# Kernel tuning notes

Measured on AMD Instinct MI355X. Metric: run time of the kernel, lower is better.

The kernel has to match this reference:

```python
"""Hybrid bidirectional encoder block (Hymba-style parallel head groups).

One layer:  h = RMSNorm(x);  [q|k|v|u] = h @ W_in  (one combined input projection)
  head group A (half the mixing width, 8 heads x 64): 2-D neighbourhood attention over the
      token grid (row = t // 64, col = t % 64), window min(8, ROWS) x 16 clamped inside the grid,
      per-head QK RMS-norm, learned per-head relative-position bias over the 2-D offset.
  head group B (other half, 4 channel groups x 128): multi-scale centred mean pooling
      (windows 2/4/8/16, cumulative-sum form, border windows average valid positions only)
      minus the token, per-group linear map, learned per-channel scale.
  x = x + concat(A, B) @ W_out;   x = x + SwiGLU(RMSNorm(x)).
Inputs: x (BATCH, SEQ, D_MODEL) float32 plus per-layer parameters stacked on a leading DEPTH axis.
Output: (BATCH, SEQ, D_MODEL).
"""
import jax, jax.numpy as jnp
from jax import lax

D_MODEL = 1024
BATCH = 16
SEQ = 4096
DEPTH = 1

GRID_W = 64
NA_WIDTH = D_MODEL // 2
NA_HEADS = 8
NA_HEAD_DIM = NA_WIDTH // NA_HEADS
WIN_ROWS_MAX = 8
WIN_COLS = 16
POOL_WIDTH = D_MODEL - NA_WIDTH
POOL_WINDOWS = (2, 4, 8, 16)
POOL_GROUPS = len(POOL_WINDOWS)
POOL_GROUP_DIM = POOL_WIDTH // POOL_GROUPS
MIX_WIDTH = NA_WIDTH + POOL_WIDTH
IN_WIDTH = 3 * NA_WIDTH + POOL_WIDTH
D_FF = -(-8 * D_MODEL // (3 * 256)) * 256
EPS = 1e-6


def rms_norm(x, g):
    xf = x.astype(jnp.float32)
    y = xf * lax.rsqrt(jnp.mean(xf * xf, axis=-1, keepdims=True) + EPS)
    return (y * g.astype(jnp.float32)).astype(x.dtype)


def neighbourhood_attention(q, k, v, rpb):
    B, T, H, Dh = q.shape
    rows = T // GRID_W
    wr = min(WIN_ROWS_MAX, rows)
    q = q.reshape(B, rows, GRID_W, H, Dh)
    k = k.reshape(B, rows, GRID_W, H, Dh)
    v = v.reshape(B, rows, GRID_W, H, Dh)
    row_start = jnp.clip(jnp.arange(rows) - wr // 2, 0, rows - wr)
    cols = jnp.arange(GRID_W)
    col_idx = jnp.clip(cols - WIN_COLS // 2, 0, GRID_W - WIN_COLS)[:, None] + jnp.arange(WIN_COLS)
    col_rel = col_idx - cols[:, None] + (WIN_COLS - 1)
    rpb_cols = rpb.astype(jnp.float32)[:, :, col_rel]
    scale = Dh ** -0.5

    def one_row(r):
        rs = row_start[r]
        kb = lax.dynamic_slice_in_dim(k, rs, wr, axis=1)
        vb = lax.dynamic_slice_in_dim(v, rs, wr, axis=1)
        kg = kb[:, :, col_idx]
        vg = vb[:, :, col_idx]
        qr = lax.dynamic_index_in_dim(q, r, axis=1, keepdims=False)
        row_rel = rs + jnp.arange(wr) - r + (WIN_ROWS_MAX - 1)
        bias = jnp.transpose(rpb_cols[:, row_rel], (0, 2, 1, 3))
        s = jnp.einsum('bqhd,bwqkhd->bhqwk', qr, kg,
                       preferred_element_type=jnp.float32) * scale + bias[None]
        p = jax.nn.softmax(s.reshape(B, H, GRID_W, wr * WIN_COLS), axis=-1)
        p = p.reshape(B, H, GRID_W, wr, WIN_COLS).astype(v.dtype)
        return jnp.einsum('bhqwk,bwqkhd->bqhd', p, vg)

    out = lax.map(one_row, jnp.arange(rows))
    return jnp.moveaxis(out, 0, 1).reshape(B, T, H * Dh)


def multiscale_pool(u, w_pool, pool_scale):
    B, T, C = u.shape
    uf = u.astype(jnp.float32)
    csum = jnp.concatenate([jnp.zeros((B, 1, C), jnp.float32), jnp.cumsum(uf, axis=1)], axis=1)
    t = jnp.arange(T)
    outs = []
    for g, w in enumerate(POOL_WINDOWS):
        sl = slice(g * POOL_GROUP_DIM, (g + 1) * POOL_GROUP_DIM)
        lo = jnp.clip(t - w // 2, 0, T)
        hi = jnp.clip(t + w // 2, 0, T)
        cg = csum[:, :, sl]
        mean = (cg[:, hi] - cg[:, lo]) / (hi - lo).astype(jnp.float32)[:, None]
        outs.append(mean - uf[:, :, sl])
    d = jnp.stack(outs, axis=2).astype(u.dtype)
    y = jnp.einsum('btgc,gcd->btgd', d, w_pool).reshape(B, T, C)
    return y * pool_scale


def setup_inputs(seed: int = 0) -> dict:
    key = jax.random.key(seed)
    ks = jax.random.split(key, 14)
    f32 = jnp.float32
    nrm = lambda k, shape, fan_in: jax.random.normal(k, shape, f32) * fan_in ** -0.5
    gain = lambda k, shape: 1.0 + 0.02 * jax.random.normal(k, shape, f32)
    return {
        "x": jax.random.normal(ks[0], (BATCH, SEQ, D_MODEL), f32),
        "norm1_g": gain(ks[1], (DEPTH, D_MODEL)),
        "w_in": nrm(ks[2], (DEPTH, D_MODEL, IN_WIDTH), D_MODEL),
        "q_norm_g": gain(ks[3], (DEPTH, NA_HEAD_DIM)),
        "k_norm_g": gain(ks[4], (DEPTH, NA_HEAD_DIM)),
        "rpb": 0.1 * jax.random.normal(ks[5], (DEPTH, NA_HEADS, 2 * WIN_ROWS_MAX - 1, 2 * WIN_COLS - 1), f32),
        "w_pool": nrm(ks[6], (DEPTH, POOL_GROUPS, POOL_GROUP_DIM, POOL_GROUP_DIM), POOL_GROUP_DIM),
        "pool_scale": gain(ks[7], (DEPTH, POOL_WIDTH)),
        "w_out": nrm(ks[8], (DEPTH, MIX_WIDTH, D_MODEL), MIX_WIDTH),
        "norm2_g": gain(ks[9], (DEPTH, D_MODEL)),
        "w_gate": nrm(ks[10], (DEPTH, D_MODEL, D_FF), D_MODEL),
        "w_up": nrm(ks[11], (DEPTH, D_MODEL, D_FF), D_MODEL),
        "w_down": nrm(ks[12], (DEPTH, D_FF, D_MODEL), D_FF),
    }


def reference(x, norm1_g, w_in, q_norm_g, k_norm_g, rpb, w_pool, pool_scale, w_out,
              norm2_g, w_gate, w_up, w_down):
    B, T, _ = x.shape
    for l in range(DEPTH):
        h = rms_norm(x, norm1_g[l])
        proj = h @ w_in[l]
        q = proj[..., :NA_WIDTH].reshape(B, T, NA_HEADS, NA_HEAD_DIM)
        k = proj[..., NA_WIDTH:2 * NA_WIDTH].reshape(B, T, NA_HEADS, NA_HEAD_DIM)
        v = proj[..., 2 * NA_WIDTH:3 * NA_WIDTH].reshape(B, T, NA_HEADS, NA_HEAD_DIM)
        u = proj[..., 3 * NA_WIDTH:]
        q = rms_norm(q, q_norm_g[l])
        k = rms_norm(k, k_norm_g[l])
        a = neighbourhood_attention(q, k, v, rpb[l])
        p = multiscale_pool(u, w_pool[l], pool_scale[l])
        x = x + jnp.concatenate([a, p], axis=-1) @ w_out[l]
        h2 = rms_norm(x, norm2_g[l])
        x = x + (jax.nn.silu(h2 @ w_gate[l]) * (h2 @ w_up[l])) @ w_down[l]
    return x
```

## Files before the change

### kernel.hip

```cpp
#include <hip/hip_runtime.h>
#include <cstdio>
#include <cstdint>

#define LAS __attribute__((address_space(3)))
#define GAS __attribute__((address_space(1)))
typedef unsigned short bf16_t;
typedef short bf16x8 __attribute__((ext_vector_type(8)));
typedef short s16x4 __attribute__((ext_vector_type(4)));
typedef float f32x4 __attribute__((ext_vector_type(4)));
typedef float f32x2 __attribute__((ext_vector_type(2)));
typedef unsigned u32x4 __attribute__((ext_vector_type(4)));
typedef unsigned u32x2 __attribute__((ext_vector_type(2)));

constexpr int BATCH = 16, SEQ = 4096, D = 1024, M = BATCH * SEQ;
constexpr int NA = 512, NHEAD = 8, HD = 64, NIN = 2048, FF = 2816, NGU = 2 * FF;
constexpr float EPS = 1e-6f;
constexpr float LOG2E = 1.4426950408889634f;

__device__ __forceinline__ unsigned cvt_pk_bf16(float lo, float hi) { unsigned r; asm volatile("v_cvt_pk_bf16_f32 %0, %1, %2" : "=v"(r) : "v"(lo), "v"(hi)); return r; }

namespace pg8 {
constexpr int BM = 256, BK = 64, HALF = 128, HTB = HALF * BK * 2, STAGE_BYTES = 8 * HTB, NXCD = 8, WGM = 8;

__host__ __device__ __forceinline__ int lds_byte(int r, int c) { const int st = (r >> 4) * 2 + (c >> 5), rr = r & 15, cc = c & 31, ob = rr * 64 + cc * 2; return st * 1024 + (ob ^ (((ob >> 9) & 1) << 5)); }
// ... 164 lines not shown
            asm volatile("" ::: "memory"); }
#undef ED_LOAD
    }
};

template <class Epi, class Sched, bool ALIGN_EPI = false, bool SP2 = false>
__device__ __forceinline__ void gemm_phase(LAS unsigned char* lds, const Gemm g, const Sched& S, const Epi& E) {
    const int tid = threadIdx.x, wid = __builtin_amdgcn_readfirstlane(tid >> 6), lane = tid & 63, wr = wid >> 2, wc = wid & 3, fr = lane & 15, fq = lane >> 4;
    const int K = g.K, nt = K / BK;
    unsigned voffA[2], voffB[2];
#pragma unroll
    for (int i = 0; i < 2; ++i) { int R, C; stage_rc(tid * 16 + i * 8192, R, C); const int Rb = Epi::PERM ? ((R & ~31) + perm32(R & 31)) : R;
        voffA[i] = (unsigned)(R * K + C) * 2u; voffB[i] = (unsigned)(Rb * K + C) * 2u; }
    const size_t kstep = (size_t)(BK * 2);
    const size_t hstep = (size_t)HALF * K * 2;
    const size_t tstep = 2 * hstep;
    const unsigned ldsw = (unsigned)wid * 1024u;
    const int aoff = lds_byte(wr * 64 + fr, fq * 8), boff = lds_byte(wc * 32 + fr, fq * 8);
#define PG8_SA(b, h) (((b) * 2 + (h)) * HTB)
#define PG8_SB(b, h) ((4 + (b) * 2 + (h)) * HTB)
#define PG8_STAGE(bufoff, gbase, voff) do { _Pragma("unroll") for (int _i = 0; _i < 2; ++_i) \
        __builtin_amdgcn_global_load_lds((const unsigned*)((const char*)(gbase) + (voff)[_i]), (LAS unsigned*)(lds + (bufoff) + ldsw + _i * 8192), 16, 0, 0); } while (0)
#define PG8_LDA(dst, b, h) do { _Pragma("unroll") for (int m = 0; m < 4; ++m) _Pragma("unroll") for (int k = 0; k < 2; ++k) dst[m][k] = *(const LAS bf16x8*)(lds + PG8_SA(b, h) + aoff + m * 2048 + k * 1024); } while (0)
#define PG8_LDB(dst, b, h) do { _Pragma("unroll") for (int n = 0; n < 2; ++n) _Pragma("unroll") for (int k = 0; k < 2; ++k) dst[n][k] = *(const LAS bf16x8*)(lds + PG8_SB(b, h) + boff + n * 2048 + k * 1024); } while (0)
#define PG8_MMA(ai, bj, At, Bt) do { __builtin_amdgcn_s_setprio(1); _Pragma("unroll") for (int m = 0; m < 4; ++m) _Pragma("unroll") for (int n = 0; n < 2; ++n) _Pragma("unroll") for (int k = 0; k < 2; ++k) \
        acc[ai][bj][m][n] = __builtin_amdgcn_mfma_f32_16x16x32_bf16(Bt[n][k], At[m][k], acc[ai][bj][m][n], 0, 0, 0); __builtin_amdgcn_s_setprio(0); } while (0)
#define PG8_WAIT_V(n) asm volatile("s_waitcnt vmcnt(" #n ")" ::: "memory")
#define PG8_WAIT_L(n) asm volatile("s_waitcnt lgkmcnt(" #n ")" ::: "memory")
#define PG8_BAR __builtin_amdgcn_s_barrier()
#define PG8_SCHED __builtin_amdgcn_sched_barrier(0)
    Unit cur, nxt; int ui = 0;
    if (!S.next(0, cur)) return;
    f32x4 acc[2][2][4][2];
#pragma unroll
    for (int a = 0; a < 2; ++a)
#pragma unroll
        for (int b = 0; b < 2; ++b)
#pragma unroll
            for (int m = 0; m < 4; ++m)
#pragma unroll
                for (int n = 0; n < 2; ++n) acc[a][b][m][n] = (f32x4){0.f, 0.f, 0.f, 0.f};
    bf16x8 At[4][2], B0[2][2], B1[2][2];
    const char* cA = (const char*)g.A + (size_t)cur.pm * tstep; const char* cB = (const char*)g.Bt + (size_t)cur.pn * tstep;
    S.a_ready(cur);
    if constexpr (SP2) {
        PG8_STAGE(PG8_SB(0, 0), cB, voffB); PG8_STAGE(PG8_SB(0, 1), cB + hstep, voffB); PG8_STAGE(PG8_SA(0, 0), cA, voffA); PG8_STAGE(PG8_SA(0, 1), cA + hstep, voffA);
        if (wr == 1) PG8_BAR;
        PG8_WAIT_V(2); PG8_BAR;
        PG8_STAGE(PG8_SB(1, 0), cB + kstep, voffB); PG8_STAGE(PG8_SA(1, 0), cA + kstep, voffA); PG8_STAGE(PG8_SB(1, 1), cB + hstep + kstep, voffB);
        PG8_WAIT_V(6); PG8_BAR;
    } else {
        PG8_STAGE(PG8_SB(0, 0), cB, voffB); PG8_STAGE(PG8_SA(0, 0), cA, voffA); PG8_STAGE(PG8_SB(0, 1), cB + hstep, voffB); PG8_STAGE(PG8_SA(0, 1), cA + hstep, voffA);
        if (wr == 1) PG8_BAR;
        PG8_WAIT_V(4); PG8_BAR;
        PG8_STAGE(PG8_SB(1, 0), cB + kstep, voffB); PG8_STAGE(PG8_SA(1, 0), cA + kstep, voffA); PG8_STAGE(PG8_SB(1, 1), cB + hstep + kstep, voffB);
        PG8_WAIT_V(6); PG8_BAR;
    }
    for (;;) {
        const bool has_next = S.next(ui + 1, nxt);
        const char* nA = has_next ? (const char*)g.A + (size_t)nxt.pm * tstep : cA; const char* nB = has_next ? (const char*)g.Bt + (size_t)nxt.pn * tstep : cB;
        for (int t = 0; t < nt; t += 2) {
            const bool last = (t == nt - 2);
            const char* a1 = cA + (size_t)(t + 1) * kstep;
            const char* a2 = last ? nA : cA + (size_t)(t + 2) * kstep; const char* b2 = last ? nB : cB + (size_t)(t + 2) * kstep;
            const char* a3 = a2 + kstep; const char* b3 = b2 + kstep;
            if (last && has_next) S.a_ready(nxt);
            if constexpr (SP2) {
            PG8_LDB(B0, 0, 0); PG8_LDB(B1, 0, 1); PG8_SCHED; PG8_LDA(At, 0, 0); PG8_STAGE(PG8_SA(1, 1), a1 + hstep, voffA);
            PG8_WAIT_V(8); PG8_WAIT_L(0); PG8_BAR; PG8_MMA(0, 0, At, B0); PG8_MMA(0, 1, At, B1); PG8_BAR; PG8_SCHED;
            PG8_LDA(At, 0, 1); PG8_STAGE(PG8_SB(0, 0), b2, voffB); PG8_STAGE(PG8_SB(0, 1), b2 + hstep, voffB); PG8_STAGE(PG8_SA(0, 0), a2, voffA);
            PG8_WAIT_V(8); PG8_WAIT_L(0); PG8_BAR; PG8_MMA(1, 0, At, B0); PG8_MMA(1, 1, At, B1); PG8_BAR; PG8_SCHED;
            PG8_LDB(B0, 1, 0); PG8_LDB(B1, 1, 1); PG8_SCHED; PG8_LDA(At, 1, 0); PG8_STAGE(PG8_SA(0, 1), a2 + hstep, voffA);
            PG8_WAIT_V(8); PG8_WAIT_L(0); PG8_BAR; PG8_MMA(0, 0, At, B0); PG8_MMA(0, 1, At, B1); PG8_BAR; PG8_SCHED;
            PG8_LDA(At, 1, 1); PG8_STAGE(PG8_SB(1, 0), b3, voffB); PG8_STAGE(PG8_SB(1, 1), b3 + hstep, voffB); PG8_STAGE(PG8_SA(1, 0), a3, voffA);
            PG8_WAIT_V(8); PG8_WAIT_L(0); PG8_BAR; PG8_MMA(1, 0, At, B0); PG8_MMA(1, 1, At, B1); PG8_BAR; PG8_SCHED;
            } else {
            PG8_LDB(B0, 0, 0); PG8_SCHED; PG8_LDA(At, 0, 0); PG8_STAGE(PG8_SA(1, 1), a1 + hstep, voffA);
            PG8_WAIT_L(8); PG8_BAR; PG8_WAIT_L(0); PG8_MMA(0, 0, At, B0); PG8_BAR; PG8_SCHED;
            PG8_LDB(B1, 0, 1); PG8_STAGE(PG8_SB(0, 0), b2, voffB);
            PG8_BAR; PG8_WAIT_L(0); PG8_MMA(0, 1, At, B1); PG8_BAR;
            PG8_LDA(At, 0, 1); PG8_STAGE(PG8_SA(0, 0), a2, voffA);
            PG8_BAR; PG8_WAIT_L(0); PG8_MMA(1, 0, At, B0); PG8_BAR; PG8_SCHED;
            PG8_STAGE(PG8_SB(0, 1), b2 + hstep, voffB);
            PG8_WAIT_V(6); PG8_BAR; PG8_MMA(1, 1, At, B1); PG8_BAR;
            PG8_LDB(B0, 1, 0); PG8_SCHED; PG8_LDA(At, 1, 0); PG8_STAGE(PG8_SA(0, 1), a2 + hstep, voffA);
            PG8_WAIT_L(8); PG8_BAR; PG8_WAIT_L(0); PG8_MMA(0, 0, At, B0); PG8_BAR; PG8_SCHED;
            PG8_LDB(B1, 1, 1); PG8_STAGE(PG8_SB(1, 0), b3, voffB);
            PG8_BAR; PG8_WAIT_L(0); PG8_MMA(0, 1, At, B1); PG8_BAR;
            PG8_LDA(At, 1, 1); PG8_STAGE(PG8_SA(1, 0), a3, voffA);
            PG8_BAR; PG8_WAIT_L(0); PG8_MMA(1, 0, At, B0); PG8_BAR; PG8_SCHED;
            PG8_STAGE(PG8_SB(1, 1), b3 + hstep, voffB);
            PG8_WAIT_V(6); PG8_BAR; PG8_MMA(1, 1, At, B1); PG8_BAR;
            }
        }
        if constexpr (ALIGN_EPI) { if (wr == 0) PG8_BAR; }
        if constexpr (!Epi::AFTER_DRAIN) { E(acc, cur, wr, wc, fr, fq); S.done(cur); }
        if (!has_next) break;
#pragma unroll
        for (int a = 0; a < 2; ++a)
#pragma unroll
            for (int b = 0; b < 2; ++b)
#pragma unroll
                for (int m = 0; m < 4; ++m)
#pragma unroll
                    for (int n = 0; n < 2; ++n) acc[a][b][m][n] = (f32x4){0.f, 0.f, 0.f, 0.f};
        cur = nxt; cA = nA; cB = nB; ++ui;
        if constexpr (ALIGN_EPI) { if (wr == 1) PG8_BAR; }
    }
    PG8_WAIT_V(0);
    if constexpr (!ALIGN_EPI) { if (wr == 0) PG8_BAR; }
    PG8_BAR;
#undef PG8_SA
#undef PG8_SB
#undef PG8_STAGE
#undef PG8_LDA
#undef PG8_LDB
#undef PG8_MMA
#undef PG8_WAIT_V
#undef PG8_WAIT_L
#undef PG8_BAR
#undef PG8_SCHED
}
}

constexpr int NWAVES = 8;
#ifndef MK_N_LAUNCHES
#define MK_N_LAUNCHES 1
#endif
constexpr int N_LAUNCHES = MK_N_LAUNCHES;
constexpr int PER_PHASE = 6;
#ifndef PG8_SP2
#define PG8_SP2 true
#endif

constexpr size_t MiB = 1u << 20;
constexpr size_t WS_CTL = 0, CTL_ZERO_BYTES = 1 * MiB;
constexpr size_t WS_WIN = 2 * MiB;
constexpr size_t WS_WOUT = 6 * MiB;
constexpr size_t WS_WGU = 8 * MiB;
constexpr size_t WS_WDN = 20 * MiB;
constexpr size_t WS_XN = 32 * MiB;
constexpr size_t WS_QKVZ = 160 * MiB;
constexpr size_t WS_ACT = 416 * MiB;
constexpr size_t WS_XB = 768 * MiB;
constexpr size_t WS_END = 896 * MiB;
static_assert(WS_WGU + (size_t)NGU * D * 2 <= WS_WDN && WS_WDN + (size_t)D * FF * 2 <= WS_XN && WS_ACT + (size_t)M * FF * 2 <= WS_END, "d_ws map");
constexpr int CW_BAR = 4096;
constexpr int CW_SS = 65536;
static_assert((size_t)(CW_SS + 2 * M) * 4 <= CTL_ZERO_BYTES, "ss, rrow inside the control region");

constexpr int RING_OFF = 0, RING_BYTES = 131072;
constexpr int LDSCTL_OFF = 157696, MISC_OFF = LDSCTL_OFF + 320;
constexpr int LDS_GAIN_OFF = LDSCTL_OFF + 512;
constexpr int LDS_BYTES = 163840;

typedef GAS unsigned gu32;
#define RLX_AGENT __ATOMIC_RELAXED, __HIP_MEMORY_SCOPE_AGENT
#define LDS_WAIT() asm volatile("s_waitcnt lgkmcnt(0)" ::: "memory")
__device__ __forceinline__ unsigned f2bf(float f) { unsigned u = __builtin_bit_cast(unsigned, f); return (u + 0x7fffu + ((u >> 16) & 1u)) >> 16; }
__device__ __forceinline__ unsigned pk2(float lo, float hi) { return f2bf(lo) | (f2bf(hi) << 16); }
__device__ __forceinline__ float bflo(unsigned w) { return __builtin_bit_cast(float, w << 16); }
__device__ __forceinline__ float bfhi(unsigned w) { return __builtin_bit_cast(float, w & 0xffff0000u); }

#define XB_TMO      128
#define XB_XCNT(j)  (256  + 64 * (j))
#define XB_XSUB(j)  (1280 + 64 * (j))
#define XB_XGEN(j)  (2304 + 64 * (j))
#define XB_TOP      3328
#define XB_TOPGEN   3392
#define XCD_BAR_WORDS 3456
#define XB_SPIN_CAP (1u << 18)

__device__ __forceinline__ unsigned xb_ld(unsigned* p)              { return __hip_atomic_load(p, __ATOMIC_RELAXED, __HIP_MEMORY_SCOPE_AGENT); }
__device__ __forceinline__ unsigned xb_add(unsigned* p, unsigned v) { return __hip_atomic_fetch_add(p, v, __ATOMIC_RELAXED, __HIP_MEMORY_SCOPE_AGENT); }
__device__ __forceinline__ unsigned xb_xcc_id() { return (unsigned)__builtin_amdgcn_s_getreg((3 << 11) | 20) & 0xFu; }
#define XB_SPIN(cond, bar) do { unsigned _sp = 0; while (cond) { __builtin_amdgcn_s_sleep(1); \
    if ((++_sp & 255u) == 0u) { if (xb_ld(&(bar)[XB_TMO])) break; if (_sp > XB_SPIN_CAP) { atomicAdd(&(bar)[XB_TMO], 1u); break; } } } } while (0)

struct XcdBarrier { unsigned* bar; unsigned x; volatile LAS unsigned* st; };

__device__ __forceinline__ XcdBarrier xcd_barrier_post(unsigned* bar, volatile LAS unsigned* st) {
    XcdBarrier b; b.bar = bar; b.x = xb_xcc_id(); b.st = st;
    if (threadIdx.x == 0) (void)xb_add(&bar[XB_XCNT(b.x)], 1u);
    return b;
}
__device__ __forceinline__ void xcd_barrier_complete(unsigned* bar, unsigned x, unsigned& nloc, unsigned& nx) {
    const unsigned G = gridDim.x * gridDim.y * gridDim.z;
    unsigned sum, cnt, mine, sp = 0u;
    for (;;) {
        sum = 0u; cnt = 0u; mine = 0u;
#pragma unroll
        for (unsigned j = 0; j < 16; ++j) { const unsigned c = xb_ld(&bar[XB_XCNT(j)]); sum += c; cnt += (c > 0u) ? 1u : 0u; mine = (j == x) ? c : mine; }
        if (sum == G) break;
        __builtin_amdgcn_s_sleep(1);
        if ((++sp & 255u) == 0u) { if (xb_ld(&bar[XB_TMO])) break; if (sp > XB_SPIN_CAP) { atomicAdd(&bar[XB_TMO], 1u); break; } }
    }
    nloc = mine > 0u ? mine : 1u; nx = cnt > 0u ? cnt : 1u;
}
__device__ __forceinline__ void xcd_barrier(const XcdBarrier& b) {
    asm volatile("s_waitcnt vmcnt(0)" ::: "memory");
    __syncthreads();
    if (threadIdx.x == 0) {
        unsigned* bar = b.bar;
        __builtin_amdgcn_s_waitcnt(0);
        unsigned nloc = b.st[0], nx = b.st[1];
        if (nloc == 0u) { xcd_barrier_complete(bar, b.x, nloc, nx); b.st[0] = nloc; b.st[1] = nx; }
        const unsigned old = xb_add(&bar[XB_XSUB(b.x)], 1u);
        const unsigned gen = old / nloc;
        if (old + 1u == (gen + 1u) * nloc) {
            __builtin_amdgcn_fence(__ATOMIC_RELEASE, "agent");
            asm volatile("s_waitcnt vmcnt(0)" ::: "memory");
            const unsigned og = xb_add(&bar[XB_TOP], 1u);
            const unsigned tg = og / nx;
            if (og + 1u == (tg + 1u) * nx) xb_add(&bar[XB_TOPGEN], 1u);
            else XB_SPIN(xb_ld(&bar[XB_TOPGEN]) == tg, bar);
            __builtin_amdgcn_fence(__ATOMIC_ACQUIRE, "agent");
            xb_add(&bar[XB_XGEN(b.x)], 1u);
            asm volatile("s_waitcnt vmcnt(0)" ::: "memory");
        } else {
            XB_SPIN(xb_ld(&bar[XB_XGEN(b.x)]) == gen, bar);
            __builtin_amdgcn_fence(__ATOMIC_ACQUIRE, "agent");
            asm volatile("s_waitcnt vmcnt(0)" ::: "memory");
        }
    }
    __syncthreads();
}

struct Frame {
    LAS unsigned char* lds;
    volatile LAS unsigned* MISC;
    gu32* ctl;
    int tid, lane, wave;
    int vcu, G;
    const float *x, *g1, *w_in, *gq, *gk, *rpb, *w_pool, *pscale, *w_out, *g2, *w_gate, *w_up, *w_down;
    float* out;
    bf16_t *Win_t, *Wout_t, *Wgu_t, *Wdn_t;
    bf16_t *XN, *QKVZ, *XB, *ACT;
    float* ss; float* rrow; bf16_t* MIX;
};

__device__ __forceinline__ float wave_sum(float v) {
#pragma unroll
    for (int o = 1; o < 64; o <<= 1) v += __shfl_xor(v, o);
    return v;
}

__device__ __forceinline__ void p0_tile_out(bf16_t* WT, int K, int drow0, int k0, LAS float* scr, int lane) {
    LDS_WAIT(); asm volatile("" ::: "memory");
    const int c = lane & 7;
#pragma unroll
    for (int j = 0; j < 4; ++j) { const int n = (lane >> 3) + 8 * j; const LAS float* s = scr + (8 * c) * 33 + n;
        u32x4 o; o.x = pk2(s[0 * 33], s[1 * 33]); o.y = pk2(s[2 * 33], s[3 * 33]); o.z = pk2(s[4 * 33], s[5 * 33]); o.w = pk2(s[6 * 33], s[7 * 33]);
        *(GAS u32x4*)(WT + (size_t)(drow0 + n) * K + k0 + 8 * c) = o; }
    LDS_WAIT(); asm volatile("" ::: "memory");
}
__device__ __forceinline__ void p0_transpose_item(const float* W, int ldw, int K, int k0, int n0, const float* gkv, bf16_t* WT, int drow0, LAS float* scr, int lane) {
#pragma unroll
    for (int i = 0; i < 32; ++i) { const int kk = 2 * i + (lane >> 5); float v = W[(size_t)(k0 + kk) * ldw + n0 + (lane & 31)]; if (gkv) v *= gkv[k0 + kk]; scr[kk * 33 + (lane & 31)] = v; }
    p0_tile_out(WT, K, drow0, k0, scr, lane);
}
__device__ __forceinline__ void p0_fold_item(const float* w_in, const float* w_pool, const float* pscale, int k0, int n0z, bf16_t* WT, int drow0, int lane) {
    const int n = lane & 31, kh = lane >> 5, g = n0z >> 7, d = (n0z & 127) + n;
    float acc[4] = {0.f, 0.f, 0.f, 0.f};
    const float* wrow = w_in + (size_t)(k0 + 4 * kh) * NIN + 3 * NA + 128 * g;
    const float* wp = w_pool + (size_t)g * 128 * 128 + d;
#pragma unroll 8
    for (int c4 = 0; c4 < 32; ++c4) {
        const float p0 = wp[(4 * c4 + 0) * 128], p1 = wp[(4 * c4 + 1) * 128], p2 = wp[(4 * c4 + 2) * 128], p3 = wp[(4 * c4 + 3) * 128];
#pragma unroll
        for (int i = 0; i < 4; ++i) { const f32x4 w = *(const f32x4*)(wrow + (size_t)i * NIN + 4 * c4); acc[i] += (w[0] * p0 + w[1] * p1) + (w[2] * p2 + w[3] * p3); }
    }
    const float ps = pscale[n0z + n];
    float hi[4];
#pragma unroll
    for (int i = 0; i < 4; ++i) { acc[i] *= ps; hi[i] = __shfl(acc[i], (lane + 32) & 63); }
    if (lane < 32) { u32x4 o; o.x = pk2(acc[0], acc[1]); o.y = pk2(acc[2], acc[3]); o.z = pk2(hi[0], hi[1]); o.w = pk2(hi[2], hi[3]);
        *(GAS u32x4*)(WT + (size_t)(drow0 + n) * D + k0) = o; }
}
__device__ __forceinline__ int win_drow(int n0) { const int pn = n0 >> 8, c = n0 & 255; return 256 * pn + 128 * ((c >> 5) & 1) + 32 * (c >> 6); }

template <int R> __device__ __forceinline__ void rms_rows(const float* x, const f32x4 (&gg)[4], bf16_t* XN, float* rrow, int m0, int lane) {
    f32x4 v[R][4]; float s[R];
#pragma unroll
    for (int r = 0; r < R; ++r) { const GAS f32x4* xr = (const GAS f32x4*)(x + (size_t)(m0 + r) * D) + lane;
#pragma unroll
        for (int j = 0; j < 4; ++j) v[r][j] = xr[64 * j]; }
#pragma unroll
    for (int r = 0; r < R; ++r) { float a = 0.f;
#pragma unroll
        for (int j = 0; j < 4; ++j) a += (v[r][j].x * v[r][j].x + v[r][j].y * v[r][j].y) + (v[r][j].z * v[r][j].z + v[r][j].w * v[r][j].w);
        s[r] = a; }
#pragma unroll
    for (int o = 1; o < 64; o <<= 1) {
#pragma unroll
        for (int r = 0; r < R; ++r) s[r] += __shfl_xor(s[r], o); }
#pragma unroll
    for (int r = 0; r < R; ++r) { const float ms = s[r] * (1.f / D) + EPS, rstd = __builtin_amdgcn_rsqf(ms);
        if (lane == 0) rrow[m0 + r] = ms * rstd;
        GAS unsigned long long* o8 = (GAS unsigned long long*)(XN + (size_t)(m0 + r) * D) + lane;
#pragma unroll
        for (int j = 0; j < 4; ++j) o8[64 * j] = (unsigned long long)pk2(v[r][j].x * rstd * gg[j].x, v[r][j].y * rstd * gg[j].y) | ((unsigned long long)pk2(v[r][j].z * rstd * gg[j].z, v[r][j].w * rstd * gg[j].w) << 32); }
}

__device__ __forceinline__ void p0_prologue(Frame& F) {
    LAS float* scr = (LAS float*)(F.lds + RING_OFF + F.wave * 16384);
    if (F.wave >= 4) {
        const int gw = F.vcu * 4 + (F.wave - 4), NGW = F.G * 4;
        constexpr int KB = D / 64;
        constexpr int I_QKV = KB * (3 * NA / 32), I_O = KB * (D / 32), I_G = KB * (FF / 32), I_DN = (FF / 64) * (D / 32);
        constexpr int NITEMS = I_QKV + I_O + 2 * I_G + I_DN;
        for (int it = gw; it < (D / 8) * (NA / 32); it += NGW) { const int nb = it & 15, kb = it >> 4; p0_fold_item(F.w_in, F.w_pool, F.pscale, 8 * kb, 32 * nb, F.Win_t, win_drow(3 * NA + 32 * nb), F.lane); }
        for (int it = gw; it < NITEMS; it += NGW) {
            int r = it;
            if (r < I_QKV) { const int nb = r % (3 * NA / 32), kb = r / (3 * NA / 32); p0_transpose_item(F.w_in, NIN, D, 64 * kb, 32 * nb, nullptr, F.Win_t, win_drow(32 * nb), scr, F.lane); continue; } r -= I_QKV;
            if (r < I_O) { const int nb = r % (D / 32), kb = r / (D / 32); p0_transpose_item(F.w_out, D, D, 64 * kb, 32 * nb, nullptr, F.Wout_t, 32 * nb, scr, F.lane); continue; } r -= I_O;
            if (r < 2 * I_G) { const int up = r >= I_G; if (up) r -= I_G; const int nb = r % (FF / 32), kb = r / (FF / 32), n0 = 32 * nb;
                p0_transpose_item(up ? F.w_up : F.w_gate, FF, D, 64 * kb, n0, F.g2, F.Wgu_t, 256 * (n0 >> 7) + (n0 & 127) + 128 * up, scr, F.lane); continue; } r -= 2 * I_G;
            { const int nb = r % (D / 32), kb = r / (D / 32); p0_transpose_item(F.w_down, D, FF, 64 * kb, 32 * nb, nullptr, F.Wdn_t, 32 * nb, scr, F.lane); }
        }
    }
    f32x4 gg[4];
#pragma unroll
    for (int j = 0; j < 4; ++j) gg[j] = *((const f32x4*)F.g1 + F.lane + 64 * j);
    const int RPW = (M + F.G - 1) / F.G, rbeg = F.vcu * RPW, rend = (rbeg + RPW) < M ? (rbeg + RPW) : M, nb8 = (rend - rbeg) / 8;
    volatile LAS unsigned* tick = F.MISC + 16;
    for (;;) {
        unsigned t = 0; if (F.lane == 0) t = __hip_atomic_fetch_add((LAS unsigned*)tick, 1u, __ATOMIC_RELAXED, __HIP_MEMORY_SCOPE_WORKGROUP);
        t = __builtin_amdgcn_readfirstlane(t);
        if ((int)t >= nb8) break;
        rms_rows<8>(F.x, gg, F.XN, F.rrow, rbeg + 8 * (int)t, F.lane);
    }
    if (F.wave == 0) for (int m = rbeg + 8 * nb8; m < rend; ++m) rms_rows<1>(F.x, gg, F.XN, F.rrow, m, F.lane);
}

constexpr int AT_IMG = 15 * 40 * 128;
constexpr int AT_A = 0;
constexpr int AT_B = AT_IMG;
constexpr int AT_TAB = 2 * AT_IMG;
static_assert(AT_TAB + 15 * 64 * 4 <= LDSCTL_OFF, "attention LDS map");
__device__ __forceinline__ int rs_of(int r) { int v = r - 4; v = v < 0 ? 0 : v; return v > 56 ? 56 : v; }

struct AttnUnit { int b, h, jh, r0, krow_lo, nrows; };
__device__ __forceinline__ AttnUnit attn_decode(int un) {
    AttnUnit u; const int bh = un >> 4, rc = (un >> 1) & 7; u.jh = un & 1; u.b = bh >> 3; u.h = bh & 7;
    u.r0 = 8 * rc; u.krow_lo = rs_of(u.r0); u.nrows = rs_of(u.r0 + 7) + 8 - u.krow_lo;
    return u;
}
__device__ __forceinline__ void glds16(const void* gsrc, unsigned lds_dst) { unsigned keep;
    asm volatile("s_mov_b32 %0, m0\n\ts_mov_b32 m0, %2\n\ts_nop 0\n\tglobal_load_lds_dwordx4 %1, off\n\ts_mov_b32 m0, %0" : "=&s"(keep) : "v"(gsrc), "s"(lds_dst) : "memory"); }
#define ATT_WAIT_BAR() do { asm volatile("s_waitcnt vmcnt(0) lgkmcnt(0)" ::: "memory"); __builtin_amdgcn_s_barrier(); asm volatile("" ::: "memory"); } while (0)
template <int KIND> __device__ __forceinline__ void attn_dma(unsigned dst, const bf16_t* src, const AttnUnit& u, int wid, int lane) {
    const int np = u.nrows * 5;
    const char* base = (const char*)(src + ((size_t)(u.b * NHEAD + u.h) * SEQ + u.krow_lo * 64 + 24 * u.jh) * HD);
#pragma unroll
    for (int it = 0; it < 10; ++it) {
        const int pi = it * 8 + wid;
        if (pi < np) {
            const int w = (pi * 205) >> 10, p = pi - 5 * w, c = 8 * p + (lane >> 3);
            const int sw = (KIND == 0) ? (((c >> 1) & 1) | (((c >> 3) & 3) << 1)) : ((((c >> 1) & 1) << 1) | (((c >> 3) & 1) << 2));
            const int ch = (lane & 7) ^ sw;
            const char* gp = base + (w * 64 + c) * (HD * 2) + ch * 16;
            glds16(gp, (unsigned)__builtin_amdgcn_readfirstlane(dst + pi * 1024));
        }
    }
}

__device__ __forceinline__ void p2_attention(Frame& F, const bf16_t* Qg, const bf16_t* Kg, const bf16_t* Vg, bf16_t* MIX) {
    const int lane = F.lane, wid = F.wave;
    LAS unsigned char* lds = F.lds;
    const unsigned lds0 = (unsigned)(size_t)F.lds;
    const int q = lane & 15, g = lane >> 4;
    constexpr int NUNITS = BATCH * NHEAD * 16, UW = 8;
    for (int uidx = F.vcu * UW; uidx < NUNITS; uidx += F.G * UW) {
        const int h = (uidx >> 4) & 7;
        __syncthreads();
        {   LAS float* tab = (LAS float*)(lds + AT_TAB);
            for (int i = F.tid; i < 15 * 64; i += NWAVES * 64) { const int rr = i >> 6, cc = (i & 63) - 16; tab[i] = (cc >= 0 && cc < 31) ? F.rpb[h * 465 + rr * 31 + cc] * LOG2E : 0.f; } }
        AttnUnit u = attn_decode(uidx);
        attn_dma<0>(lds0 + AT_A, Kg, u, wid, lane);
        bf16x8 qf[2][2];
#pragma unroll
        for (int jb = 0; jb < 2; ++jb) { const bf16_t* qp = Qg + ((size_t)(u.b * NHEAD + u.h) * SEQ + (u.r0 + wid) * 64 + 32 * u.jh + 16 * jb + q) * HD + 8 * g; qf[jb][0] = *(const bf16x8*)qp; qf[jb][1] = *(const bf16x8*)(qp + 32); }
        ATT_WAIT_BAR();
        for (int ui = 0; ui < UW; ++ui) {
            asm volatile("" : "+v"(qf[0][0]), "+v"(qf[0][1]), "+v"(qf[1][0]), "+v"(qf[1][1]));
            attn_dma<1>(lds0 + AT_B, Vg, u, wid, lane);
            const int r = u.r0 + wid, rs = rs_of(r), wbase = rs - u.krow_lo;
            u32x4 pw[2][8]; float il[2];
#pragma unroll
            for (int jb = 0; jb < 2; ++jb) {
                const int o = 8 * jb, kcol0 = 24 * u.jh + o, cq = 32 * u.jh + 16 * jb + q;
                int cs = cq - 8; cs = cs < 0 ? 0 : cs; cs = cs > 48 ? 48 : cs;
                f32x4 sc[8][2];
                {
                    const int fk = ((q >> 1) & 1) | (((jb + (q >> 2)) & 3) << 1), x0 = g ^ fk;
                    const LAS unsigned char* ka = lds + AT_A + (wbase * 40 + o + 8 * (q >> 2) + (q & 3)) * 128;
                    const LAS unsigned char* k0p = ka + x0 * 16;
                    const LAS unsigned char* k1p = ka + (x0 ^ 4) * 16;
#pragma unroll
                    for (int wl = 0; wl < 8; ++wl)
#pragma unroll
                        for (int blk = 0; blk < 2; ++blk) {
                            const bf16x8 k0 = *(const LAS bf16x8*)(k0p + wl * 5120 + blk * 512), k1 = *(const LAS bf16x8*)(k1p + wl * 5120 + blk * 512);
                            f32x4 a = (f32x4){0.f, 0.f, 0.f, 0.f};
                            a = __builtin_amdgcn_mfma_f32_16x16x32_bf16(k0, qf[jb][0], a, 0, 0, 0);
                            a = __builtin_amdgcn_mfma_f32_16x16x32_bf16(k1, qf[jb][1], a, 0, 0, 0);
                            sc[wl][blk] = a;
                        }
                }
                const LAS float* tab = (const LAS float*)(lds + AT_TAB) + (rs - r + 7) * 64 + 16 + (kcol0 - cq + 15) + 8 * g;
                const int voff = kcol0 + 8 * g - cs;
                float mx = -INFINITY;
#pragma unroll
                for (int wl = 0; wl < 8; ++wl)
#pragma unroll
                    for (int blk = 0; blk < 2; ++blk)
#pragma unroll
                        for (int e = 0; e < 4; ++e) {
                            const int ep = 4 * blk + e;
                            float s_ = sc[wl][blk][e] + tab[wl * 64 + ep];
                            s_ = ((unsigned)(voff + ep) < 16u) ? s_ : -INFINITY;
                            sc[wl][blk][e] = s_; mx = fmaxf(mx, s_);
                        }
                mx = fmaxf(mx, __shfl_xor(mx, 16)); mx = fmaxf(mx, __shfl_xor(mx, 32));
                float l = 0.f;
#pragma unroll
                for (int wl = 0; wl < 8; ++wl) {
                    float p[8];
#pragma unroll
                    for (int blk = 0; blk < 2; ++blk)
#pragma unroll
                        for (int e = 0; e < 4; ++e) { p[4 * blk + e] = __builtin_amdgcn_exp2f(sc[wl][blk][e] - mx); l += p[4 * blk + e]; }
                    pw[jb][wl].x = cvt_pk_bf16(p[0], p[1]); pw[jb][wl].y = cvt_pk_bf16(p[2], p[3]); pw[jb][wl].z = cvt_pk_bf16(p[4], p[5]); pw[jb][wl].w = cvt_pk_bf16(p[6], p[7]);
                }
                l += __shfl_xor(l, 16); l += __shfl_xor(l, 32);
                il[jb] = __builtin_amdgcn_rcpf(l);
            }
            ATT_WAIT_BAR();
            AttnUnit un = u; bf16x8 nq[2][2];
#pragma unroll
            for (int jb = 0; jb < 2; ++jb) { nq[jb][0] = qf[jb][0]; nq[jb][1] = qf[jb][1]; }
            if (ui < UW - 1) {
                un = attn_decode(uidx + ui + 1);
                attn_dma<0>(lds0 + AT_A, Kg, un, wid, lane);
#pragma unroll
                for (int jb = 0; jb < 2; ++jb) { const bf16_t* qp = Qg + ((size_t)(un.b * NHEAD + un.h) * SEQ + (un.r0 + wid) * 64 + 32 * un.jh + 16 * jb + q) * HD + 8 * g; nq[jb][0] = *(const bf16x8*)qp; nq[jb][1] = *(const bf16x8*)(qp + 32); }
            }
#pragma unroll
            for (int jb = 0; jb < 2; ++jb) {
                const int o = 8 * jb, cq = 32 * u.jh + 16 * jb + q;
                f32x4 ov[4];
#pragma unroll
                for (int n = 0; n < 4; ++n) ov[n] = (f32x4){0.f, 0.f, 0.f, 0.f};
                {
                    const int qr = q >> 2, p = lane & 3;
                    const int fv = (((qr >> 1) & 1) << 1) | (((jb + g) & 1) << 2);
                    const LAS unsigned char* vb = lds + AT_B + (wbase * 40 + o + 8 * g + qr) * 128 + (p >> 1) * 16 + (p & 1) * 8;
                    const LAS unsigned char* vn[4];
#pragma unroll
                    for (int n = 0; n < 4; ++n) vn[n] = vb + ((2 * n) ^ fv) * 16;
#pragma unroll
                    for (int wl = 0; wl < 8; ++wl) {
                        const bf16x8 pf = __builtin_bit_cast(bf16x8, pw[jb][wl]);
#pragma unroll
                        for (int n = 0; n < 4; ++n) {
                            const s16x4 lo = __builtin_bit_cast(s16x4, __builtin_amdgcn_ds_read_tr16_b64_v4i16((LAS s16x4*)(vn[n] + wl * 5120)));
                            const s16x4 hi = __builtin_bit_cast(s16x4, __builtin_amdgcn_ds_read_tr16_b64_v4i16((LAS s16x4*)(vn[n] + wl * 5120 + 512)));
                            const bf16x8 vf = (bf16x8){lo[0], lo[1], lo[2], lo[3], hi[0], hi[1], hi[2], hi[3]};
                            ov[n] = __builtin_amdgcn_mfma_f32_16x16x32_bf16(vf, pf, ov[n], 0, 0, 0);
                        }
                    }
                }
                bf16_t* op = MIX + ((size_t)(u.b * SEQ + r * 64 + cq)) * D + u.h * HD + 4 * g;
#pragma unroll
                for (int n = 0; n < 4; ++n) { u32x2 w; w.x = cvt_pk_bf16(ov[n][0] * il[jb], ov[n][1] * il[jb]); w.y = cvt_pk_bf16(ov[n][2] * il[jb], ov[n][3] * il[jb]); *(u32x2*)(op + 16 * n) = w; }
            }
            ATT_WAIT_BAR();
            u = un;
#pragma unroll
            for (int jb = 0; jb < 2; ++jb) { qf[jb][0] = nq[jb][0]; qf[jb][1] = nq[jb][1]; }
        }
    }
}

__device__ __forceinline__ void up8(const u32x4 w, float (&v)[8]) {
    v[0] = bflo(w.x); v[1] = bfhi(w.x); v[2] = bflo(w.y); v[3] = bfhi(w.y); v[4] = bflo(w.z); v[5] = bfhi(w.z); v[6] = bflo(w.w); v[7] = bfhi(w.w);
}
__device__ __forceinline__ void pool_run(const bf16_t* __restrict__ Zg, bf16_t* __restrict__ MIX, int gw, int lane) {
    const int tb = 32 * gw, b = tb >> 12, t0 = tb & (SEQ - 1);
    const int half = 1 << (lane >> 4);
    const bf16_t* zb = Zg + (size_t)(b * SEQ) * NA + 8 * lane;
    bf16_t* ob = MIX + (size_t)(b * SEQ) * D + NA + 8 * lane;
    float S[8];
#pragma unroll
    for (int e = 0; e < 8; ++e) S[e] = 0.f;
    {   u32x4 w[16];
#pragma unroll
        for (int d = 0; d < 16; ++d) { int i = t0 + d - 8; i = i < 0 ? 0 : i; i = i > SEQ - 1 ? SEQ - 1 : i; w[d] = *(const u32x4*)(zb + (size_t)i * NA); }
#pragma unroll
        for (int d = 0; d < 16; ++d) { const int dd = d - 8, i = t0 + dd; const float mk = (dd >= -half && dd < half && i >= 0 && i < SEQ) ? 1.f : 0.f; float v[8]; up8(w[d], v);
#pragma unroll
            for (int e = 0; e < 8; ++e) S[e] += mk * v[e]; } }
    for (int c = 0; c < 4; ++c) {
        u32x4 zt[8], za[8], zs[8];
#pragma unroll
        for (int k = 0; k < 8; ++k) { const int t = t0 + 8 * c + k; int ia = t + half, is = t - half; ia = ia > SEQ - 1 ? SEQ - 1 : ia; is = is < 0 ? 0 : is;
            zt[k] = *(const u32x4*)(zb + (size_t)t * NA); za[k] = *(const u32x4*)(zb + (size_t)ia * NA); zs[k] = *(const u32x4*)(zb + (size_t)is * NA); }
#pragma unroll
        for (int k = 0; k < 8; ++k) { const int t = t0 + 8 * c + k;
            const int lo = (t - half) < 0 ? 0 : (t - half), hi = (t + half) > SEQ ? SEQ : (t + half);
            const float inv = 1.0f / (float)(hi - lo);
            float v[8]; up8(zt[k], v);
            u32x4 w;
            w.x = cvt_pk_bf16(S[0] * inv - v[0], S[1] * inv - v[1]); w.y = cvt_pk_bf16(S[2] * inv - v[2], S[3] * inv - v[3]);
            w.z = cvt_pk_bf16(S[4] * inv - v[4], S[5] * inv - v[5]); w.w = cvt_pk_bf16(S[6] * inv - v[6], S[7] * inv - v[7]);
            *(u32x4*)(ob + (size_t)t * D) = w;
            const float ma = (t + half < SEQ) ? 1.f : 0.f, ms = (t - half >= 0) ? 1.f : 0.f;
            float a[8], s[8]; up8(za[k], a); up8(zs[k], s);
#pragma unroll
            for (int e = 0; e < 8; ++e) S[e] += ma * a[e] - ms * s[e]; }
    }
}

__device__ __forceinline__ void p2_mixer(Frame& F) {
    const bf16_t* Qg = F.QKVZ; const bf16_t* Kg = F.QKVZ + (size_t)M * NA; const bf16_t* Vg = F.QKVZ + 2 * (size_t)M * NA; const bf16_t* Zg = F.QKVZ + 3 * (size_t)M * NA;
    bf16_t* MIX = F.MIX;
    for (int gw = F.vcu * NWAVES + F.wave; gw < M / 32; gw += F.G * NWAVES) pool_run(Zg, MIX, gw, F.lane);
    p2_attention(F, Qg, Kg, Vg, MIX);
    __syncthreads();
}

struct Args { const float* in[13]; float* out; unsigned char* ws; int ph_lo, ph_hi, li, pad; };
__global__ void __launch_bounds__(NWAVES * 64, 2) fwd_megakernel(Args args) {
    extern __shared__ __attribute__((aligned(16))) unsigned char lds[];
    Frame F;
    F.lds = (LAS unsigned char*)lds;
    F.MISC = (volatile LAS unsigned*)(F.lds + MISC_OFF);
    F.tid = threadIdx.x; F.lane = F.tid & 63; F.wave = __builtin_amdgcn_readfirstlane(F.tid >> 6);
    F.G = gridDim.x; { const int bx = blockIdx.x; F.vcu = (F.G % 8 == 0) ? (bx % 8) * (F.G / 8) + bx / 8 : bx; }
    unsigned char* ws = args.ws;
    F.ctl = (gu32*)(ws + WS_CTL);
    F.x = args.in[0]; F.g1 = args.in[1]; F.w_in = args.in[2]; F.gq = args.in[3]; F.gk = args.in[4]; F.rpb = args.in[5]; F.w_pool = args.in[6];
    F.pscale = args.in[7]; F.w_out = args.in[8]; F.g2 = args.in[9]; F.w_gate = args.in[10]; F.w_up = args.in[11]; F.w_down = args.in[12]; F.out = args.out;
    F.Win_t = (bf16_t*)(ws + WS_WIN); F.Wout_t = (bf16_t*)(ws + WS_WOUT); F.Wgu_t = (bf16_t*)(ws + WS_WGU); F.Wdn_t = (bf16_t*)(ws + WS_WDN);
    F.XN = (bf16_t*)(ws + WS_XN); F.QKVZ = (bf16_t*)(ws + WS_QKVZ); F.XB = (bf16_t*)(ws + WS_XB); F.ACT = (bf16_t*)(ws + WS_ACT);
    F.ss = (float*)(ws + WS_CTL) + CW_SS; F.rrow = (float*)(ws + WS_CTL) + CW_SS + M; F.MIX = (bf16_t*)(ws + WS_ACT);
    for (int u = F.tid; u < (LDS_BYTES - LDSCTL_OFF) / 4; u += NWAVES * 64) ((LAS unsigned*)(F.lds + LDSCTL_OFF))[u] = 0u;
    __syncthreads();
    XcdBarrier bar; bar.bar = (unsigned*)(F.ctl + CW_BAR); bar.x = 0; bar.st = nullptr;
    if (N_LAUNCHES != PER_PHASE) bar = xcd_barrier_post((unsigned*)(F.ctl + CW_BAR), F.MISC + 8);
#define GRID_BAR() do { if (N_LAUNCHES != PER_PHASE) xcd_barrier(bar); } while (0)
    const int lo = args.ph_lo, hi = args.ph_hi;
#define IN(k) (lo <= (k) && (k) < hi)
#define BOTH(k) (IN(k) && IN((k) + 1))

    if (IN(0)) { p0_prologue(F); if (BOTH(0)) GRID_BAR(); }

    if (IN(1)) {
        pg8::Gemm g{F.XN, F.Win_t, M, NIN, D}; pg8::StaticOrder S; S.init(M, NIN, F.G, (int)blockIdx.x);
        { LAS float* gl = (LAS float*)(F.lds + LDS_GAIN_OFF);
          if (F.tid < 64) gl[F.tid] = F.gq[F.tid] * (0.125f * LOG2E); else if (F.tid < 128) gl[F.tid] = F.gk[F.tid - 64];
          __syncthreads(); }
        pg8::EpiIn E{F.QKVZ, (const LAS float*)(F.lds + LDS_GAIN_OFF)};
        pg8::gemm_phase<pg8::EpiIn, pg8::StaticOrder, true, PG8_SP2>(F.lds + RING_OFF, g, S, E);
        if (BOTH(1)) GRID_BAR();
    }

    if (IN(2)) { p2_mixer(F); if (BOTH(2)) GRID_BAR(); }

    if (IN(3)) {
        pg8::Gemm g{F.MIX, F.Wout_t, M, D, D}; pg8::StaticOrder S; S.init(M, D, F.G, (int)blockIdx.x);
        pg8::EpiOut E{F.XN, F.rrow, F.g1, F.XB, F.ss};
        pg8::gemm_phase<pg8::EpiOut, pg8::StaticOrder, true, PG8_SP2>(F.lds + RING_OFF, g, S, E);
        if (BOTH(3)) GRID_BAR();
    }

    if (IN(4)) {
        pg8::Gemm g{F.XB, F.Wgu_t, M, NGU, D}; pg8::StaticOrder S; S.init(M, NGU, F.G, (int)blockIdx.x);
        pg8::EpiGU E{F.ACT, F.ss};
        pg8::gemm_phase<pg8::EpiGU, pg8::StaticOrder, true, PG8_SP2>(F.lds + RING_OFF, g, S, E);
        if (BOTH(4)) GRID_BAR();
    }

    if (IN(5)) {
        pg8::Gemm g{F.ACT, F.Wdn_t, M, D, FF}; pg8::StaticOrder S; S.init(M, D, F.G, (int)blockIdx.x);
        pg8::EpiDown E{F.XB, F.out};
        pg8::gemm_phase<pg8::EpiDown, pg8::StaticOrder, true, PG8_SP2>(F.lds + RING_OFF, g, S, E);
    }
#undef IN
#undef BOTH
#undef GRID_BAR
}

extern "C" void kernel_launch(void* const* d_in, const int* in_sizes, int n_in, void* d_out, int out_size, void* d_ws, size_t ws_size, hipStream_t stream) {
    static int grid = 0;
    if (grid == 0) {
        if (n_in != 13 || in_sizes[0] != M * D || out_size != M * D || ws_size < WS_END) { fprintf(stderr, "kernel_launch: unexpected shapes (n_in %d, in0 %d, out %d, ws %zu); nothing launched\n", n_in, n_in > 0 ? in_sizes[0] : -1, out_size, ws_size); grid = -1; return; }
        int dev = 0, cus = 0, per_cu = 0;
        if (hipGetDevice(&dev) != hipSuccess || hipDeviceGetAttribute(&cus, hipDeviceAttributeMultiprocessorCount, dev) != hipSuccess) { fprintf(stderr, "kernel_launch: device query failed\n"); grid = -1; return; }
        if (hipFuncSetAttribute((const void*)fwd_megakernel, hipFuncAttributeMaxDynamicSharedMemorySize, LDS_BYTES) != hipSuccess) { fprintf(stderr, "kernel_launch: hipFuncSetAttribute failed\n"); grid = -1; return; }
        if (hipOccupancyMaxActiveBlocksPerMultiprocessor(&per_cu, (const void*)fwd_megakernel, NWAVES * 64, LDS_BYTES) != hipSuccess || per_cu < 1) {
            fprintf(stderr, "kernel_launch: occupancy query reports %d workgroups per CU; nothing launched\n", per_cu); (void)hipGetLastError(); grid = -1; return; }
        (void)hipGetLastError();
        grid = cus;
    }
    if (grid < 0) return;
    if (hipMemsetAsync((char*)d_ws + WS_CTL, 0, CTL_ZERO_BYTES, stream) != hipSuccess) { fprintf(stderr, "kernel_launch: hipMemsetAsync failed\n"); return; }
    Args a{};
    for (int i = 0; i < 13; ++i) a.in[i] = (const float*)d_in[i];
    a.out = (float*)d_out; a.ws = (unsigned char*)d_ws;
    for (int li = 0; li < N_LAUNCHES; ++li) {
        a.ph_lo = (N_LAUNCHES == PER_PHASE) ? li : 0; a.ph_hi = (N_LAUNCHES == PER_PHASE) ? li + 1 : PER_PHASE; a.li = li;
        hipLaunchKernelGGL(fwd_megakernel, dim3(grid), dim3(NWAVES * 64), LDS_BYTES, stream, a);
        const hipError_t le = hipPeekAtLastError();
        if (le != hipSuccess) { fprintf(stderr, "kernel_launch: launch %d failed: %s\n", li, hipGetErrorName(le)); break; }
    }
}
```

Before: 1.552 ms.

## Interleave weight transpose items with RMSNorm rows across all waves in prologue

The prologue previously split the work so that waves 4 and up transposed weights while the other waves did RMSNorm rows through a shared atomic ticket. Now every wave runs a single loop that, on each iteration, issues loads for one weight-transpose tile and one 8-row RMSNorm block, then finishes both. The aim is to overlap the two memory streams and balance load across all waves rather than leaving one group idle while the other finishes. It raises register pressure (32 weight values plus a 32-vector row buffer per lane) and inlines the transpose logic, which could reduce occupancy.

```diff
diff --git a/kernel.hip b/kernel.hip
--- a/kernel.hip
+++ b/kernel.hip
@@ -490,35 +490,75 @@
         for (int j = 0; j < 4; ++j) o8[64 * j] = (unsigned long long)pk2(v[r][j].x * rstd * gg[j].x, v[r][j].y * rstd * gg[j].y) | ((unsigned long long)pk2(v[r][j].z * rstd * gg[j].z, v[r][j].w * rstd * gg[j].w) << 32); }
 }
 
+struct P0Item { const float* W; const float* gk; bf16_t* WT; int ldw, K, k0, n0, drow0; };
 __device__ __forceinline__ void p0_prologue(Frame& F) {
     LAS float* scr = (LAS float*)(F.lds + RING_OFF + F.wave * 16384);
-    if (F.wave >= 4) {
-        const int gw = F.vcu * 4 + (F.wave - 4), NGW = F.G * 4;
-        constexpr int KB = D / 64;
-        constexpr int I_QKV = KB * (3 * NA / 32), I_O = KB * (D / 32), I_G = KB * (FF / 32), I_DN = (FF / 64) * (D / 32);
-        constexpr int NITEMS = I_QKV + I_O + 2 * I_G + I_DN;
-        for (int it = gw; it < (D / 8) * (NA / 32); it += NGW) { const int nb = it & 15, kb = it >> 4; p0_fold_item(F.w_in, F.w_pool, F.pscale, 8 * kb, 32 * nb, F.Win_t, win_drow(3 * NA + 32 * nb), F.lane); }
-        for (int it = gw; it < NITEMS; it += NGW) {
-            int r = it;
-            if (r < I_QKV) { const int nb = r % (3 * NA / 32), kb = r / (3 * NA / 32); p0_transpose_item(F.w_in, NIN, D, 64 * kb, 32 * nb, nullptr, F.Win_t, win_drow(32 * nb), scr, F.lane); continue; } r -= I_QKV;
-            if (r < I_O) { const int nb = r % (D / 32), kb = r / (D / 32); p0_transpose_item(F.w_out, D, D, 64 * kb, 32 * nb, nullptr, F.Wout_t, 32 * nb, scr, F.lane); continue; } r -= I_O;
-            if (r < 2 * I_G) { const int up = r >= I_G; if (up) r -= I_G; const int nb = r % (FF / 32), kb = r / (FF / 32), n0 = 32 * nb;
-                p0_transpose_item(up ? F.w_up : F.w_gate, FF, D, 64 * kb, n0, F.g2, F.Wgu_t, 256 * (n0 >> 7) + (n0 & 127) + 128 * up, scr, F.lane); continue; } r -= 2 * I_G;
-            { const int nb = r % (D / 32), kb = r / (D / 32); p0_transpose_item(F.w_down, D, FF, 64 * kb, 32 * nb, nullptr, F.Wdn_t, 32 * nb, scr, F.lane); }
-        }
-    }
+    const int gw = F.vcu * NWAVES + F.wave, NGW = F.G * NWAVES, lane = F.lane;
+    constexpr int KB = D / 64;
+    constexpr int I_QKV = KB * (3 * NA / 32), I_O = KB * (D / 32), I_G = KB * (FF / 32), I_DN = (FF / 64) * (D / 32);
+    constexpr int NITEMS = I_QKV + I_O + 2 * I_G + I_DN;
+    for (int it = gw; it < (D / 8) * (NA / 32); it += NGW) { const int nb = it & 15, kb = it >> 4; p0_fold_item(F.w_in, F.w_pool, F.pscale, 8 * kb, 32 * nb, F.Win_t, win_drow(3 * NA + 32 * nb), lane); }
     f32x4 gg[4];
 #pragma unroll
-    for (int j = 0; j < 4; ++j) gg[j] = *((const f32x4*)F.g1 + F.lane + 64 * j);
+    for (int j = 0; j < 4; ++j) gg[j] = *((const f32x4*)F.g1 + lane + 64 * j);
     const int RPW = (M + F.G - 1) / F.G, rbeg = F.vcu * RPW, rend = (rbeg + RPW) < M ? (rbeg + RPW) : M, nb8 = (rend - rbeg) / 8;
     volatile LAS unsigned* tick = F.MISC + 16;
-    for (;;) {
-        unsigned t = 0; if (F.lane == 0) t = __hip_atomic_fetch_add((LAS unsigned*)tick, 1u, __ATOMIC_RELAXED, __HIP_MEMORY_SCOPE_WORKGROUP);
-        t = __builtin_amdgcn_readfirstlane(t);
-        if ((int)t >= nb8) break;
-        rms_rows<8>(F.x, gg, F.XN, F.rrow, rbeg + 8 * (int)t, F.lane);
-    }
-    if (F.wave == 0) for (int m = rbeg + 8 * nb8; m < rend; ++m) rms_rows<1>(F.x, gg, F.XN, F.rrow, m, F.lane);
+    int it = gw; bool rows_left = true;
+    while (it < NITEMS || rows_left) {
+        const bool has_item = it < NITEMS; P0Item I{};
+        if (has_item) {
+            int r = it;
+            if (r < I_QKV) { const int nb = r % (3 * NA / 32), kb = r / (3 * NA / 32); I = P0Item{F.w_in, nullptr, F.Win_t, NIN, D, 64 * kb, 32 * nb, win_drow(32 * nb)}; }
+            else if ((r -= I_QKV) < I_O) { const int nb = r % (D / 32), kb = r / (D / 32); I = P0Item{F.w_out, nullptr, F.Wout_t, D, D, 64 * kb, 32 * nb, 32 * nb}; }
+            else if ((r -= I_O) < 2 * I_G) { const int up = r >= I_G; if (up) r -= I_G; const int nb = r % (FF / 32), kb = r / (FF / 32), n0 = 32 * nb;
+                I = P0Item{up ? F.w_up : F.w_gate, F.g2, F.Wgu_t, FF, D, 64 * kb, n0, 256 * (n0 >> 7) + (n0 & 127) + 128 * up}; }
+            else { r -= 2 * I_G; const int nb = r % (D / 32), kb = r / (D / 32); I = P0Item{F.w_down, nullptr, F.Wdn_t, D, FF, 64 * kb, 32 * nb, 32 * nb}; }
+        }
+        float wv[32];
+        if (has_item) {
+#pragma unroll
+            for (int i = 0; i < 32; ++i) { const int kk = 2 * i + (lane >> 5); wv[i] = I.W[(size_t)(I.k0 + kk) * I.ldw + I.n0 + (lane & 31)]; }
+        }
+        int m0 = 0;
+        if (rows_left) { unsigned t = 0; if (lane == 0) t = __hip_atomic_fetch_add((LAS unsigned*)tick, 1u, __ATOMIC_RELAXED, __HIP_MEMORY_SCOPE_WORKGROUP);
+            t = __builtin_amdgcn_readfirstlane(t); rows_left = (int)t < nb8; m0 = rbeg + 8 * (int)t; }
+        f32x4 v[8][4];
+        if (rows_left) {
+#pragma unroll
+            for (int r = 0; r < 8; ++r) { const GAS f32x4* xr = (const GAS f32x4*)(F.x + (size_t)(m0 + r) * D) + lane;
+#pragma unroll
+                for (int j = 0; j < 4; ++j) v[r][j] = xr[64 * j]; }
+        }
+        if (has_item) {
+            if (I.gk) {
+#pragma unroll
+                for (int i = 0; i < 32; ++i) wv[i] *= I.gk[I.k0 + 2 * i + (lane >> 5)];
+            }
+#pragma unroll
+            for (int i = 0; i < 32; ++i) scr[(2 * i + (lane >> 5)) * 33 + (lane & 31)] = wv[i];
+            p0_tile_out(I.WT, I.K, I.drow0, I.k0, scr, lane);
+        }
+        if (rows_left) {
+            float s[8];
+#pragma unroll
+            for (int r = 0; r < 8; ++r) { float a = 0.f;
+#pragma unroll
+                for (int j = 0; j < 4; ++j) a += (v[r][j].x * v[r][j].x + v[r][j].y * v[r][j].y) + (v[r][j].z * v[r][j].z + v[r][j].w * v[r][j].w);
+                s[r] = a; }
+#pragma unroll
+            for (int o = 1; o < 64; o <<= 1) {
+#pragma unroll
+                for (int r = 0; r < 8; ++r) s[r] += __shfl_xor(s[r], o); }
+#pragma unroll
+            for (int r = 0; r < 8; ++r) { const float ms = s[r] * (1.f / D) + EPS, rstd = __builtin_amdgcn_rsqf(ms);
+                if (lane == 0) F.rrow[m0 + r] = ms * rstd;
+                GAS unsigned long long* o8 = (GAS unsigned long long*)(F.XN + (size_t)(m0 + r) * D) + lane;
+#pragma unroll
+                for (int j = 0; j < 4; ++j) o8[64 * j] = (unsigned long long)pk2(v[r][j].x * rstd * gg[j].x, v[r][j].y * rstd * gg[j].y) | ((unsigned long long)pk2(v[r][j].z * rstd * gg[j].z, v[r][j].w * rstd * gg[j].w) << 32); }
+        }
+        it += NGW;
+    }
+    if (F.wave == 0) for (int m = rbeg + 8 * nb8; m < rend; ++m) rms_rows<1>(F.x, gg, F.XN, F.rrow, m, lane);
 }
 
 constexpr int AT_IMG = 15 * 40 * 128;
```

Measured after the change: 1.525 ms. About the same (-1.8%).
